# Performance work log

Hardware: AMD Instinct MI355X
Metric: run time of the kernel (lower is better)

Reference implementation:

```python
"""One layer of a chunk-causal hybrid streaming-encoder trunk (Hymba-style parallel head groups).

Inputs:
  x          (BATCH, SEQ, D_MODEL)  residual stream
  p          (DEPTH, BATCH, SEQ, PLE_DIM)  per-layer input embeddings
  positions  (BATCH, SEQ) int32     absolute frame positions (streaming offset + index)
  layer parameters stacked along a leading DEPTH axis
Output:
  (BATCH, SEQ, D_MODEL)

Per layer:
  h = RMSNorm_pre(x)
  [sb_q|sb_k|sb_v|sb_gate|c_q|c_kv|k_rope|mla_gate] = h @ W_in      (one combined input projection)
  group A: stick-breaking attention (strictly causal, no positions)  -> head RMSNorm -> * silu(sb_gate)
  group B: multi-head latent attention, low-rank q / kv, decoupled rotary key,
           block-causal chunk mask                                  -> head RMSNorm -> * silu(mla_gate)
  y = concat(A, B) @ W_out                                          (one output projection)
  x = x + RMSNorm_post(y)                                           (sandwich norm)
  x = x + RMSNorm(p[i] @ W_ple) * sigmoid(x @ W_pg + b_pg)          (per-layer input embedding)
"""
import jax, jax.numpy as jnp
from jax import lax
import numpy as np

D_MODEL = 1024
BATCH = 8
SEQ = 4096
DEPTH = 1

CHUNK = 64
Q_BLOCK = 128

HEAD_DIM = 64
N_SB_HEADS = 8
D_SB = N_SB_HEADS * HEAD_DIM
N_MLA_HEADS = 8
QK_NOPE_DIM = 64
QK_ROPE_DIM = 32
V_HEAD_DIM = 64
Q_LORA_RANK = 256
KV_LORA_RANK = 128
D_MLA = N_MLA_HEADS * V_HEAD_DIM
D_MIX = D_SB + D_MLA
ROPE_THETA = 10000.0
PLE_DIM = 256
EPS = 1e-6

IN_SPLITS = (D_SB, D_SB, D_SB, D_SB, Q_LORA_RANK, KV_LORA_RANK, QK_ROPE_DIM, D_MLA)
D_IN = sum(IN_SPLITS)
IN_SPLIT_IDX = tuple(int(v) for v in np.cumsum(IN_SPLITS)[:-1])


def rms_norm(x, g):
    xf = x.astype(jnp.float32)
    y = xf * lax.rsqrt(jnp.mean(xf * xf, axis=-1, keepdims=True) + EPS)
    return (y * g.astype(jnp.float32)).astype(x.dtype)


def head_rms_norm(o, g):
    B, S, H, d = o.shape
    return rms_norm(o, g.reshape(H, d)).reshape(B, S, H * d)


def to_blocks(a):
    B, S = a.shape[:2]
    return a.reshape(B, S // Q_BLOCK, Q_BLOCK, *a.shape[2:]).swapaxes(0, 1)


def from_blocks(a):
    a = a.swapaxes(0, 1)
    return a.reshape(a.shape[0], a.shape[1] * a.shape[2], *a.shape[3:])


def apply_rope(x, positions):
    half = x.shape[-1] // 2
    freq = ROPE_THETA ** (-jnp.arange(half, dtype=jnp.float32) / half)
    ang = positions.astype(jnp.float32)[..., None] * freq
    ang = ang.reshape(ang.shape[:2] + (1,) * (x.ndim - 3) + (half,))
    cos, sin = jnp.cos(ang).astype(x.dtype), jnp.sin(ang).astype(x.dtype)
    x1, x2 = x[..., :half], x[..., half:]
    return jnp.concatenate([x1 * cos - x2 * sin, x2 * cos + x1 * sin], axis=-1)


def stick_breaking_attention(q, k, v):
    S = k.shape[1]
    scale = HEAD_DIM ** -0.5
    key_idx = jnp.arange(S)

    def block(args):
        b_idx, q_blk = args
        z = jnp.einsum('bqhd,bkhd->bhqk', q_blk, k).astype(jnp.float32) * scale
        t_idx = b_idx * Q_BLOCK + jnp.arange(Q_BLOCK)
        past = key_idx[None, :] < t_idx[:, None]
        log_fail = jnp.where(past, jax.nn.log_sigmoid(-z), 0.0)
        suffix = lax.cumsum(log_fail, axis=3, reverse=True) - log_fail
        w = jnp.where(past, jnp.exp(jax.nn.log_sigmoid(z) + suffix), 0.0)
        return jnp.einsum('bhqk,bkhd->bqhd', w.astype(v.dtype), v)

    out = lax.map(block, (jnp.arange(S // Q_BLOCK), to_blocks(q)))
    return from_blocks(out)


def latent_attention(q_nope, q_rope, k_nope, k_rope, v):
    S = k_nope.shape[1]
    scale = (QK_NOPE_DIM + QK_ROPE_DIM) ** -0.5
    key_chunk = jnp.arange(S) // CHUNK

    def block(args):
        b_idx, qn, qr = args
        z = (jnp.einsum('bqhd,bkhd->bhqk', qn, k_nope)
             + jnp.einsum('bqhr,bkr->bhqk', qr, k_rope)).astype(jnp.float32) * scale
        q_chunk = (b_idx * Q_BLOCK + jnp.arange(Q_BLOCK)) // CHUNK
        visible = key_chunk[None, :] <= q_chunk[:, None]
        z = jnp.where(visible, z, -jnp.inf)
        w = jax.nn.softmax(z, axis=-1)
        return jnp.einsum('bhqk,bkhd->bqhd', w.astype(v.dtype), v)

    out = lax.map(block, (jnp.arange(S // Q_BLOCK), to_blocks(q_nope), to_blocks(q_rope)))
    return from_blocks(out)


def setup_inputs(seed: int = 0) -> dict:
    key = jax.random.key(seed)
    ks = jax.random.split(key, 20)

    def w(k, shape, fan_in):
        return jax.random.normal(k, shape, jnp.float32) * fan_in ** -0.5

    def gain(k, n):
        return 1.0 + 0.05 * jax.random.normal(k, (DEPTH, n), jnp.float32)

    x = jax.random.normal(ks[0], (BATCH, SEQ, D_MODEL), jnp.float32)
    p = jax.random.normal(ks[1], (DEPTH, BATCH, SEQ, PLE_DIM), jnp.float32)
    start = jax.random.randint(ks[2], (BATCH, 1), 0, 4096, dtype=jnp.int32)
    positions = start + jnp.arange(SEQ, dtype=jnp.int32)[None, :]
    return {
        'x': x,
        'p': p,
        'positions': positions,
        'norm_pre_g': gain(ks[3], D_MODEL),
        'w_in': w(ks[4], (DEPTH, D_MODEL, D_IN), D_MODEL),
        'q_norm_g': gain(ks[5], Q_LORA_RANK),
        'w_uq': w(ks[6], (DEPTH, Q_LORA_RANK, N_MLA_HEADS * (QK_NOPE_DIM + QK_ROPE_DIM)), Q_LORA_RANK),
        'kv_norm_g': gain(ks[7], KV_LORA_RANK),
        'w_ukv': w(ks[8], (DEPTH, KV_LORA_RANK, N_MLA_HEADS * (QK_NOPE_DIM + V_HEAD_DIM)), KV_LORA_RANK),
        'sb_out_norm_g': gain(ks[9], D_SB),
        'mla_out_norm_g': gain(ks[10], D_MLA),
        'w_out': w(ks[11], (DEPTH, D_MIX, D_MODEL), D_MIX),
        'norm_post_g': gain(ks[12], D_MODEL),
        'w_ple': w(ks[13], (DEPTH, PLE_DIM, D_MODEL), PLE_DIM),
        'ple_norm_g': gain(ks[14], D_MODEL),
        'w_ple_gate': w(ks[15], (DEPTH, D_MODEL, D_MODEL), D_MODEL),
        'b_ple_gate': 0.02 * jax.random.normal(ks[16], (DEPTH, D_MODEL), jnp.float32),
    }


def reference(x, p, positions, norm_pre_g, w_in, q_norm_g, w_uq, kv_norm_g, w_ukv,
              sb_out_norm_g, mla_out_norm_g, w_out, norm_post_g, w_ple, ple_norm_g,
              w_ple_gate, b_ple_gate):
    B, S, _ = x.shape
    for i in range(DEPTH):
        h = rms_norm(x, norm_pre_g[i])
        proj = h @ w_in[i]
        sb_q, sb_k, sb_v, sb_g, c_q, c_kv, k_rope, mla_g = jnp.split(proj, IN_SPLIT_IDX, axis=-1)

        sb_o = stick_breaking_attention(sb_q.reshape(B, S, N_SB_HEADS, HEAD_DIM),
                                        sb_k.reshape(B, S, N_SB_HEADS, HEAD_DIM),
                                        sb_v.reshape(B, S, N_SB_HEADS, HEAD_DIM))
        sb_y = head_rms_norm(sb_o, sb_out_norm_g[i]) * jax.nn.silu(sb_g)

        q = (rms_norm(c_q, q_norm_g[i]) @ w_uq[i]).reshape(B, S, N_MLA_HEADS, QK_NOPE_DIM + QK_ROPE_DIM)
        q_nope, q_rope = q[..., :QK_NOPE_DIM], apply_rope(q[..., QK_NOPE_DIM:], positions)
        kv = (rms_norm(c_kv, kv_norm_g[i]) @ w_ukv[i]).reshape(B, S, N_MLA_HEADS, QK_NOPE_DIM + V_HEAD_DIM)
        k_nope, v = kv[..., :QK_NOPE_DIM], kv[..., QK_NOPE_DIM:]
        k_rope = apply_rope(k_rope, positions)
        mla_o = latent_attention(q_nope, q_rope, k_nope, k_rope, v)
        mla_y = head_rms_norm(mla_o, mla_out_norm_g[i]) * jax.nn.silu(mla_g)

        y = jnp.concatenate([sb_y, mla_y], axis=-1) @ w_out[i]
        x = x + rms_norm(y, norm_post_g[i])

        ple = rms_norm(p[i] @ w_ple[i], ple_norm_g[i])
        x = x + ple * jax.nn.sigmoid(x @ w_ple_gate[i] + b_ple_gate[i])
    return x
```

## Files before the change

### kernel.hip

```cpp
#include <hip/hip_runtime.h>
#include <cstdio>
#include <cstdint>
#include <cmath>
namespace pg8 {
#define PG8_LAS __attribute__((address_space(3)))
typedef unsigned short bf16_t;
typedef short bf16x8 __attribute__((ext_vector_type(8)));
typedef float f32x4 __attribute__((ext_vector_type(4)));
typedef unsigned u32x4 __attribute__((ext_vector_type(4)));
constexpr int BM = 256, BK = 64, HALF = 128, HTB = HALF * BK * 2  , STAGE_BYTES = 8 * HTB, NXCD = 8, WGM = 8;

__host__ __device__ __forceinline__ int lds_byte(int r, int c) { const int st = (r >> 4) * 2 + (c >> 5), rr = r & 15, cc = c & 31, ob = rr * 64 + cc * 2; return st * 1024 + (ob ^ (((ob >> 9) & 1) << 5)); }
__host__ __device__ __forceinline__ void stage_rc(int b, int& R, int& C) { const int st = b / 1024, sb = b % 1024, swz = sb ^ (((sb >> 9) & 1) << 5); R = (st >> 1) * 16 + swz / 64; C = (st & 1) * 32 + (swz % 64) / 2; }
__host__ __device__ __forceinline__ int perm32(int rho) { const int n = rho >> 4, i = rho & 15; return 8 * (i >> 2) + 4 * n + (i & 3); }

struct Unit { int pm, pn; };
struct Gemm { const bf16_t* A; const bf16_t* Bt; int M, N, K; };

struct StaticOrder {
    int nM, nN, nwg, G, c;
    __host__ __device__ void init(int M, int N, int G_, int c_) { nM = M / BM; nN = N / BM; nwg = nM * nN; G = G_; c = c_; }
    __host__ __device__ bool next(int i, Unit& u) const {
        const long L = (long)i * G + c; if (L >= nwg) return false;
        int wgid = (int)L; { const int q = nwg / NXCD, r = nwg % NXCD, xcd = wgid % NXCD, off = wgid / NXCD; wgid = (xcd < r ? xcd * (q + 1) : r * (q + 1) + (xcd - r) * q) + off; }
// ... 328 lines not shown
#pragma unroll
    for (int d0 = 0; d0 < 2; ++d0) { s16x4 lo[4], hi[4];
#pragma unroll
        for (int ks = 0; ks < 4; ++ks) {
            asm volatile("ds_read_b64_tr_b16 %0,%1 offset:%c2" : "=&v"(lo[ks]) : "v"(vb), "i"(d0 * 4096 + ks * 1024) : "memory");
            asm volatile("ds_read_b64_tr_b16 %0,%1 offset:%c2" : "=&v"(hi[ks]) : "v"(vb), "i"(d0 * 4096 + ks * 1024 + 512) : "memory"); }
        asm volatile("s_waitcnt lgkmcnt(0)" ::: "memory"); __builtin_amdgcn_sched_barrier(0);
#define A_PK(k) (bf16x8){lo[k][0], lo[k][1], lo[k][2], lo[k][3], hi[k][0], hi[k][1], hi[k][2], hi[k][3]}
        o[d0] = __builtin_amdgcn_mfma_f32_32x32x16_bf16(pa0, A_PK(0), o[d0], 0, 0, 0);
        o[d0] = __builtin_amdgcn_mfma_f32_32x32x16_bf16(pa1, A_PK(1), o[d0], 0, 0, 0);
        o[d0] = __builtin_amdgcn_mfma_f32_32x32x16_bf16(pa2, A_PK(2), o[d0], 0, 0, 0);
        o[d0] = __builtin_amdgcn_mfma_f32_32x32x16_bf16(pa3, A_PK(3), o[d0], 0, 0, 0);
#undef A_PK
    }
}
__device__ __forceinline__ float xhalf_sum(float v) { auto rr = __builtin_amdgcn_permlane32_swap(__float_as_uint(v), __float_as_uint(v), false, false); return __uint_as_float(rr[0]) + __uint_as_float(rr[1]); }
__device__ __forceinline__ float xhalf_max(float v) { auto rr = __builtin_amdgcn_permlane32_swap(__float_as_uint(v), __float_as_uint(v), false, false); return fmaxf(__uint_as_float(rr[0]), __uint_as_float(rr[1])); }

template <bool SBK> __device__ __forceinline__ void attn_unit(int b, int h, int qb, const bf16_t* Q, const bf16_t* K, const bf16_t* V, const bf16_t* gate, const float* gnorm, bf16_t* out, int goff, ALAS char* shm) {
    constexpr int DQK = SBK ? 64 : 96, QP = SBK ? 512 : 768, ND0 = DQK / 16;
    const int tid = threadIdx.x, lane = tid & 63, r32 = lane & 31, hi = lane >> 5; const int wid = __builtin_amdgcn_readfirstlane(tid >> 6);
    const long rowbase = (long)b * SEQ; const int q0 = qb * 256;
    const bf16_t* Qw = Q + (rowbase + q0 + wid * 32) * QP + h * DQK;
    const bf16_t* Kh = K + rowbase * QP + h * DQK; const bf16_t* Vh = V + rowbase * 512 + h * 64;
    const unsigned lds0 = (unsigned)(uintptr_t)shm;
    ALAS float* wsf = (ALAS float*)(shm + L_WS) + wid * 64;
    ALAS unsigned* flags = (ALAS unsigned*)(shm + L_FLAG);
    const bf16_t* ksrc = Kh + (long)lane * QP + wid * 8;
    const bf16_t* ksrc2 = Kh + (long)lane * QP + (8 + (wid & 3)) * 8;
    const bf16_t* vsrc = Vh + (long)(16 * (wid & 3) + (lane >> 2)) * 512 + (wid >> 2) * 32 + (lane & 3) * 8;
    const unsigned kdst = lds0 + L_K + wid * 1024, vdst = lds0 + L_V + wid * 1024;
    const int NT = 4 * qb + 4;
    const int tw = 4 * qb + (wid >> 1);
#define A_TILE(i) (SBK ? (NT - 1 - (i)) : (i))
#define A_DMA(i, s) do { const int t_ = A_TILE(i); glds16(ksrc + (long)t_ * 64 * QP, (unsigned)__builtin_amdgcn_readfirstlane(kdst + (s) * KSLOT)); \
        if (!SBK) glds16(ksrc2 + (long)t_ * 64 * QP, (unsigned)__builtin_amdgcn_readfirstlane(kdst + 8192 + (s) * KSLOT)); \
        glds16(vsrc + (long)t_ * 64 * 512, (unsigned)__builtin_amdgcn_readfirstlane(vdst + (s) * VSLOT)); } while (0)
    A_DMA(0, 0); A_DMA(1, 1);
    bf16x8 qr[ND0];
#pragma unroll
    for (int d0 = 0; d0 < ND0; ++d0) qr[d0] = *(const bf16x8*)(Qw + (long)r32 * QP + d0 * 16 + hi * 8);
    f32x16 o[2]; o[0] = f32x16{}; o[1] = f32x16{};
    float m_run = -INFINITY, l_run = 0.f, carry = 0.f;
    const int vb0 = (int)(lds0 + L_V) + ((lane >> 4) & 1) * 32 + (lane & 3) * 8 + (4 * hi + ((lane & 15) >> 2)) * 64;
    int slot = 0;
    for (int i = 0; i < NT; ++i) {
        if (i + 1 < NT) { if (SBK) { A_WAIT_BAR(2); } else { A_WAIT_BAR(3); } } else { A_WAIT_BAR(0); }
        if (SBK && i > 0) {
            const ALAS unsigned* fl = flags + ((i - 1) & 1) * 8; unsigned all = 1u;
#pragma unroll
            for (int w = 0; w < 8; ++w) all &= fl[w];
            if (all) break;
        }
        if (i + 2 < NT) { const int s2 = (slot >= 1) ? slot - 1 : slot + 2; A_DMA(i + 2, s2); }
        const int t = A_TILE(i);
        if (t <= tw) {
            f32x16 p0, p1;
            qkt<ND0>(p0, p1, shm + L_K + slot * KSLOT, qr, r32, hi);
            if (SBK) {
                if (t == tw) { const int qrel = 32 * (wid & 1) + r32;
#pragma unroll
                    for (int r = 0; r < 16; ++r) { const int kv = crow(r, hi); if (kv >= qrel) p0[r] = -INFINITY; if (kv + 32 >= qrel) p1[r] = -INFINITY; } }
                f32x16 s0, s1;
#pragma unroll
                for (int r = 0; r < 16; ++r) {
                    s0[r] = fmaxf(p0[r], 0.f) + __builtin_amdgcn_logf(1.0f + __builtin_amdgcn_exp2f(-fabsf(p0[r])));
                    s1[r] = fmaxf(p1[r], 0.f) + __builtin_amdgcn_logf(1.0f + __builtin_amdgcn_exp2f(-fabsf(p1[r])));
                }
                float lo_[8], up_[8];
#pragma unroll
                for (int i4 = 0; i4 < 8; ++i4) {
                    const float bs = (i4 < 4) ? ((s0[4 * i4] + s0[4 * i4 + 1]) + (s0[4 * i4 + 2] + s0[4 * i4 + 3])) : ((s1[4 * i4 - 16] + s1[4 * i4 - 15]) + (s1[4 * i4 - 14] + s1[4 * i4 - 13]));
                    auto rr = __builtin_amdgcn_permlane32_swap(__float_as_uint(bs), __float_as_uint(bs), false, false);
                    lo_[i4] = __uint_as_float(rr[0]); up_[i4] = __uint_as_float(rr[1]);
                }
                float run = carry;
#pragma unroll
                for (int i4 = 7; i4 >= 0; --i4) {
                    float c = run + (hi == 0 ? up_[i4] : 0.f);
#pragma unroll
                    for (int e = 3; e >= 0; --e) {
                        if (i4 < 4) { c += s0[4 * i4 + e]; p0[4 * i4 + e] = __builtin_amdgcn_exp2f(p0[4 * i4 + e] - c); }
                        else { c += s1[4 * i4 - 16 + e]; p1[4 * i4 - 16 + e] = __builtin_amdgcn_exp2f(p1[4 * i4 - 16 + e] - c); }
                    }
                    run += lo_[i4] + up_[i4];
                }
                carry = run;
            } else {
                float rm = fmaxf(p0[0], p1[0]);
#pragma unroll
                for (int r = 1; r < 16; ++r) rm = fmaxf(rm, fmaxf(p0[r], p1[r]));
                rm = xhalf_max(rm);
                const float m_new = fmaxf(m_run, rm);
                const float alpha = __builtin_amdgcn_exp2f(m_run - m_new);
                float ls = 0.f;
#pragma unroll
                for (int r = 0; r < 16; ++r) { p0[r] = __builtin_amdgcn_exp2f(p0[r] - m_new); p1[r] = __builtin_amdgcn_exp2f(p1[r] - m_new); ls += p0[r] + p1[r]; }
                l_run = l_run * alpha + ls; m_run = m_new;
                if (!__all(alpha == 1.0f)) {
                    if (hi == 0) wsf[r32] = alpha;
#pragma unroll
                    for (int r = 0; r < 16; ++r) { const float f = wsf[crow(r, hi)]; o[0][r] *= f; o[1][r] *= f; }
                }
            }
            u32x4 pw0, pw1, pw2, pw3;
            pw0 = (u32x4){cvtpk(p0[0], p0[1]), cvtpk(p0[2], p0[3]), cvtpk(p0[4], p0[5]), cvtpk(p0[6], p0[7])};
            pw1 = (u32x4){cvtpk(p0[8], p0[9]), cvtpk(p0[10], p0[11]), cvtpk(p0[12], p0[13]), cvtpk(p0[14], p0[15])};
            pw2 = (u32x4){cvtpk(p1[0], p1[1]), cvtpk(p1[2], p1[3]), cvtpk(p1[4], p1[5]), cvtpk(p1[6], p1[7])};
            pw3 = (u32x4){cvtpk(p1[8], p1[9]), cvtpk(p1[10], p1[11]), cvtpk(p1[12], p1[13]), cvtpk(p1[14], p1[15])};
            pv(o, vb0 + slot * VSLOT, __builtin_bit_cast(bf16x8, pw0), __builtin_bit_cast(bf16x8, pw1), __builtin_bit_cast(bf16x8, pw2), __builtin_bit_cast(bf16x8, pw3));
        }
        if (SBK) { const bool done = (t <= tw) && __all(carry > SB_DONE); if (lane == 0) flags[(i & 1) * 8 + wid] = done ? 1u : 0u; }
        slot = (slot == NSLOT - 1) ? 0 : slot + 1;
    }
    A_WAIT_BAR(0);
    float rli[16];
    if (!SBK) {
        const float lt = xhalf_sum(l_run);
        if (hi == 0) wsf[32 + r32] = lt;
#pragma unroll
        for (int r = 0; r < 16; ++r) rli[r] = __builtin_amdgcn_rcpf(wsf[32 + crow(r, hi)]);
    } else {
#pragma unroll
        for (int r = 0; r < 16; ++r) rli[r] = 1.0f;
    }
    ALAS float* stg = (ALAS float*)(shm + L_OST) + wid * 2048;
#pragma unroll
    for (int r = 0; r < 16; ++r) { const int orow = crow(r, hi);
#pragma unroll
        for (int d0 = 0; d0 < 2; ++d0) stg[orow * 64 + d0 * 32 + r32] = o[d0][r] * rli[r]; }
    const long grow0 = rowbase + q0 + wid * 32;
#pragma unroll
    for (int i = 0; i < 4; ++i) {
        const int row = i * 8 + (lane >> 3), ch = lane & 7;
        const f32x4 a = *(const ALAS f32x4*)(stg + row * 64 + ch * 8), c = *(const ALAS f32x4*)(stg + row * 64 + ch * 8 + 4);
        float ss = ((a[0] * a[0] + a[1] * a[1]) + (a[2] * a[2] + a[3] * a[3])) + ((c[0] * c[0] + c[1] * c[1]) + (c[2] * c[2] + c[3] * c[3]));
        ss += __shfl_xor(ss, 1); ss += __shfl_xor(ss, 2); ss += __shfl_xor(ss, 4);
        const float rn = 1.0f / sqrtf(ss * (1.0f / 64.0f) + kEps);
        const size_t off = (size_t)(grow0 + row) * 1024 + goff + h * 64 + ch * 8;
        const u32x4 gv = *(const u32x4*)(gate + off);
        const f32x4 g0 = *(const f32x4*)(gnorm + h * 64 + ch * 8), g1 = *(const f32x4*)(gnorm + h * 64 + ch * 8 + 4);
        float v[8];
#pragma unroll
        for (int e = 0; e < 4; ++e) { v[e] = a[e] * rn * g0[e]; v[4 + e] = c[e] * rn * g1[e]; }
        u32x4 w;
#pragma unroll
        for (int e = 0; e < 4; ++e) { const unsigned gw = gv[e]; w[e] = cvtpk(v[2 * e] * __uint_as_float(gw << 16), v[2 * e + 1] * __uint_as_float(gw & 0xffff0000u)); }
        *(u32x4*)(out + off) = w;
    }
    A_WAIT_BAR(0);
#undef A_TILE
#undef A_DMA
}
}
#include <hip/hip_cooperative_groups.h>
namespace cg = cooperative_groups;
#ifndef MK_N_LAUNCHES
#define MK_N_LAUNCHES 1
#endif
#ifndef REP_MLA
#define REP_MLA 1
#endif
#ifndef REP_SB
#define REP_SB 1
#endif
#ifndef REP_P1
#define REP_P1 1
#endif
#ifndef REP_MISC
#define REP_MISC 1
#endif
#ifndef REP_SYNC
#define REP_SYNC 0
#endif
#ifndef REP_TAIL
#define REP_TAIL 1
#endif
constexpr int NWAVES = 8;
constexpr int N_PHASES = 7;
constexpr int M = 32768, D = 1024, SEQ = 4096, NIN = 2976, NINP = 3072, PLE = 256;
constexpr size_t MiB = 1u << 20;
constexpr size_t WS_A = 0;
constexpr size_t WS_B = 64 * MiB;
constexpr size_t WS_PLE = 128 * MiB;
constexpr size_t WS_SBQ = 192 * MiB, WS_SBK = 224 * MiB, WS_SBV = 256 * MiB;
constexpr size_t WS_MQ = 288 * MiB, WS_MK = 336 * MiB, WS_MV = 384 * MiB;
constexpr size_t WS_PB = 416 * MiB, WS_CQ = 432 * MiB, WS_CKV = 448 * MiB;
constexpr size_t WS_WIN = 464 * MiB;
constexpr size_t WS_WUQ = 470 * MiB;
constexpr size_t WS_WUKV = 471 * MiB;
constexpr size_t WS_WOUT = 472 * MiB;
constexpr size_t WS_WPLE = 474 * MiB;
constexpr size_t WS_WPG = 475 * MiB;
constexpr size_t WS_CS = 477 * MiB;
constexpr size_t WS_RPRE = 481 * MiB;
constexpr size_t WS_RQSS = 482 * MiB;
constexpr size_t WS_RKVSS = 483 * MiB;
constexpr size_t WS_YSS = 484 * MiB;
constexpr size_t WS_PSS = 486 * MiB;
constexpr size_t WS_RY = 488 * MiB, WS_RP = 489 * MiB;
constexpr size_t WS_CTL = 490 * MiB, CTL_ZERO_BYTES = 16384;
constexpr size_t WS_END = 491 * MiB;
constexpr int MISC_OFF = 147456 - 256;
constexpr int LDS_BYTES = 147456;
static_assert(WS_SBK - WS_SBQ == 32 * MiB && WS_SBV - WS_SBK == 32 * MiB, "EpiProj addresses SBK/SBV relative to SBQ");
static_assert(att::L_END <= MISC_OFF && pg8::STAGE_BYTES <= MISC_OFF, "control words");
static_assert(att::L_END <= LDS_BYTES && pg8::STAGE_BYTES <= LDS_BYTES, "LDS map");

typedef unsigned short bf16;
typedef unsigned v4u __attribute__((ext_vector_type(4)));
typedef unsigned v2u __attribute__((ext_vector_type(2)));
typedef float f32x4 __attribute__((ext_vector_type(4)));
#define LAS __attribute__((address_space(3)))
__device__ __forceinline__ unsigned f2bf(float f) { unsigned u = __builtin_bit_cast(unsigned, f); return (u + 0x7fffu + ((u >> 16) & 1u)) >> 16; }
__device__ __forceinline__ unsigned pk2(float lo, float hi) { return f2bf(lo) | (f2bf(hi) << 16); }
__device__ __forceinline__ float wave_sum(float v) {
#pragma unroll
    for (int o = 1; o < 64; o <<= 1) v += __shfl_xor(v, o);
    return v;
}
__device__ __forceinline__ void transpose_item(const float* W, int K, int N, bf16* WT, int ldk, const float* gain, LAS float* scr, int item, int lane) {
    const int nblk = N / 32, kb = item / nblk, nb = item % nblk, k0 = 64 * kb, n0 = 32 * nb;
#pragma unroll 8
    for (int i = 0; i < 32; ++i) { const int kk = 2 * i + (lane >> 5); const float gk = gain ? gain[k0 + kk] : 1.0f; scr[kk * 33 + (lane & 31)] = W[(size_t)(k0 + kk) * N + n0 + (lane & 31)] * gk; }
    asm volatile("s_waitcnt lgkmcnt(0)" ::: "memory");
    const int c = lane & 7;
#pragma unroll
    for (int j = 0; j < 4; ++j) { const int n = (lane >> 3) + 8 * j; const LAS float* s = scr + (8 * c) * 33 + n;
        v4u o; o.x = pk2(s[0 * 33], s[1 * 33]); o.y = pk2(s[2 * 33], s[3 * 33]); o.z = pk2(s[4 * 33], s[5 * 33]); o.w = pk2(s[6 * 33], s[7 * 33]);
        *(v4u*)(WT + (size_t)(n0 + n) * ldk + k0 + 8 * c) = o; }
    asm volatile("s_waitcnt lgkmcnt(0)" ::: "memory");
}

#define XB_TMO      128
#define XB_XCNT(j)  (256  + 64 * (j))
#define XB_XSUB(j)  (1280 + 64 * (j))
#define XB_XGEN(j)  (2304 + 64 * (j))
#define XB_TOP      3328
#define XB_TOPGEN   3392
#define XCD_BAR_WORDS 3456
#define XB_SPIN_CAP (1u << 18)

__device__ __forceinline__ unsigned xb_ld(unsigned* p)              { return __hip_atomic_load(p, __ATOMIC_RELAXED, __HIP_MEMORY_SCOPE_AGENT); }
__device__ __forceinline__ unsigned xb_add(unsigned* p, unsigned v) { return __hip_atomic_fetch_add(p, v, __ATOMIC_RELAXED, __HIP_MEMORY_SCOPE_AGENT); }
__device__ __forceinline__ unsigned xb_xcc_id() { return (unsigned)__builtin_amdgcn_s_getreg((3 << 11) | 20) & 0xFu; }
#define XB_SPIN(cond, bar) do { unsigned _sp = 0; while (cond) { __builtin_amdgcn_s_sleep(1); \
    if ((++_sp & 255u) == 0u) { if (xb_ld(&(bar)[XB_TMO])) break; if (_sp > XB_SPIN_CAP) { atomicAdd(&(bar)[XB_TMO], 1u); break; } } } } while (0)

struct XcdBarrier {
    unsigned* bar; unsigned x;
    volatile LAS unsigned* st;
};

__device__ __forceinline__ XcdBarrier xcd_barrier_post(unsigned* bar, volatile LAS unsigned* st) {
    XcdBarrier b; b.bar = bar; b.x = xb_xcc_id(); b.st = st;
    if (threadIdx.x == 0) (void)xb_add(&bar[XB_XCNT(b.x)], 1u);
    return b;
}
__device__ __forceinline__ void xcd_barrier_complete(unsigned* bar, unsigned x, unsigned& nloc, unsigned& nx) {
    const unsigned G = gridDim.x * gridDim.y * gridDim.z;
    unsigned sum, cnt, mine, sp = 0u;
    for (;;) {
        sum = 0u; cnt = 0u; mine = 0u;
#pragma unroll
        for (unsigned j = 0; j < 16; ++j) { const unsigned c = xb_ld(&bar[XB_XCNT(j)]); sum += c; cnt += (c > 0u) ? 1u : 0u; mine = (j == x) ? c : mine; }
        if (sum == G) break;
        __builtin_amdgcn_s_sleep(1);
        if ((++sp & 255u) == 0u) { if (xb_ld(&bar[XB_TMO])) break; if (sp > XB_SPIN_CAP) { atomicAdd(&bar[XB_TMO], 1u); break; } }
    }
    nloc = mine > 0u ? mine : 1u; nx = cnt > 0u ? cnt : 1u;
}

__device__ __forceinline__ void xcd_barrier(const XcdBarrier& b) {
    asm volatile("s_waitcnt vmcnt(0)" ::: "memory");
    __syncthreads();
    if (threadIdx.x == 0) {
        unsigned* bar = b.bar;
        __builtin_amdgcn_s_waitcnt(0);
        unsigned nloc = b.st[0], nx = b.st[1];
        if (nloc == 0u) { xcd_barrier_complete(bar, b.x, nloc, nx); b.st[0] = nloc; b.st[1] = nx; }
        const unsigned old = xb_add(&bar[XB_XSUB(b.x)], 1u);
        const unsigned gen = old / nloc;
        if (old + 1u == (gen + 1u) * nloc) {
            __builtin_amdgcn_fence(__ATOMIC_RELEASE, "agent");
            asm volatile("s_waitcnt vmcnt(0)" ::: "memory");
            const unsigned og = xb_add(&bar[XB_TOP], 1u);
            const unsigned tg = og / nx;
            if (og + 1u == (tg + 1u) * nx) xb_add(&bar[XB_TOPGEN], 1u);
            else XB_SPIN(xb_ld(&bar[XB_TOPGEN]) == tg, bar);
            __builtin_amdgcn_fence(__ATOMIC_ACQUIRE, "agent");
            xb_add(&bar[XB_XGEN(b.x)], 1u);
            asm volatile("s_waitcnt vmcnt(0)" ::: "memory");
        } else {
            XB_SPIN(xb_ld(&bar[XB_XGEN(b.x)]) == gen, bar);
            __builtin_amdgcn_fence(__ATOMIC_ACQUIRE, "agent");
            asm volatile("s_waitcnt vmcnt(0)" ::: "memory");
        }
    }
    __syncthreads();
}

static_assert(XCD_BAR_WORDS * 4 <= (int)CTL_ZERO_BYTES, "barrier words inside the memset");
__device__ __forceinline__ int opq(int v) { asm volatile("" : "+s"(v)); return v; }
struct Args { const float* in[17]; const int* pos; float* out; unsigned char* ws; int ph_lo, ph_hi; };

__global__ void __launch_bounds__(NWAVES * 64, 2) fwd_kernel(Args args) {
    extern __shared__ __attribute__((aligned(16))) unsigned char lds[];
    const int tid = threadIdx.x, lane = tid & 63, wave = __builtin_amdgcn_readfirstlane(tid >> 6);
    const int G = gridDim.x; const int bx = blockIdx.x; const int vcu = (G % 8 == 0) ? (bx % 8) * (G / 8) + bx / 8 : bx;
    unsigned char* ws = args.ws;
    const float* x = args.in[0]; const float* pin = args.in[1];
    const float* g_pre = args.in[3]; const float* w_in = args.in[4]; const float* g_q = args.in[5]; const float* w_uq = args.in[6]; const float* g_kv = args.in[7]; const float* w_ukv = args.in[8];
    const float* g_sb = args.in[9]; const float* g_mla = args.in[10]; const float* w_out = args.in[11]; const float* g_post = args.in[12]; const float* w_ple = args.in[13]; const float* g_ple = args.in[14];
    const float* w_pg = args.in[15]; const float* b_pg = args.in[16];
    bf16* XB = (bf16*)(ws + WS_A); bf16* MIX = (bf16*)(ws + WS_A); bf16* X1B = (bf16*)(ws + WS_A);
    bf16* GATE = (bf16*)(ws + WS_B); bf16* YB = (bf16*)(ws + WS_B); bf16* PLEB = (bf16*)(ws + WS_PLE);
    bf16* SBQ = (bf16*)(ws + WS_SBQ); bf16* SBK = (bf16*)(ws + WS_SBK); bf16* SBV = (bf16*)(ws + WS_SBV);
    bf16* MQ = (bf16*)(ws + WS_MQ); bf16* MK = (bf16*)(ws + WS_MK); bf16* MV = (bf16*)(ws + WS_MV);
    bf16* PB = (bf16*)(ws + WS_PB); bf16* CQ = (bf16*)(ws + WS_CQ); bf16* CKV = (bf16*)(ws + WS_CKV);
    bf16* WIN = (bf16*)(ws + WS_WIN); bf16* WUQ = (bf16*)(ws + WS_WUQ); bf16* WUKV = (bf16*)(ws + WS_WUKV); bf16* WOUT = (bf16*)(ws + WS_WOUT); bf16* WPLE = (bf16*)(ws + WS_WPLE); bf16* WPG = (bf16*)(ws + WS_WPG);
    float* CS = (float*)(ws + WS_CS); float* RPRE = (float*)(ws + WS_RPRE); float* RQSS = (float*)(ws + WS_RQSS); float* RKVSS = (float*)(ws + WS_RKVSS);
    float* YSS = (float*)(ws + WS_YSS); float* PSS = (float*)(ws + WS_PSS); float* RY = (float*)(ws + WS_RY); float* RP = (float*)(ws + WS_RP);
    const int lo = args.ph_lo, hi = args.ph_hi;
#define IN(k) (lo <= (k) && (k) < hi)
#define SEAM(k) do { if (IN(k) && IN((k) + 1)) { xcd_barrier(bar); } } while (0)
    if (lo < 0) cg::this_grid().sync();
    volatile LAS unsigned* MISC = (volatile LAS unsigned*)((LAS unsigned char*)lds + MISC_OFF);
    if (tid < 8) MISC[tid] = 0u;
    __syncthreads();
    XcdBarrier bar; bar.bar = (unsigned*)(ws + WS_CTL); bar.x = 0; bar.st = nullptr;
    if (hi - lo > 1) bar = xcd_barrier_post((unsigned*)(ws + WS_CTL), MISC);
    const int gw = vcu * NWAVES + wave, NGW = G * NWAVES;

    for (int rep0 = 0; rep0 < REP_MISC; ++rep0)
    if (IN(0)) {
        LAS float* scr = (LAS float*)((LAS unsigned char*)lds + wave * 16384);
        constexpr int I_IN = 16 * 93, I_UQ = 4 * 24, I_UKV = 2 * 32, I_OUT = 16 * 32, I_PLE = 4 * 32, I_PG = 16 * 32;
        constexpr int NITEMS = I_IN + I_UQ + I_UKV + I_OUT + I_PLE + I_PG;
        for (int it = gw; it < NITEMS; it += NGW) {
            int r = it;
            if (r < I_IN) { transpose_item(w_in, 1024, NIN, WIN, 1024, g_pre, scr, r, lane); continue; } r -= I_IN;
            if (r < I_UQ) { transpose_item(w_uq, 256, 768, WUQ, 256, g_q, scr, r, lane); continue; } r -= I_UQ;
            if (r < I_UKV) { transpose_item(w_ukv, 128, 1024, WUKV, 256, g_kv, scr, r, lane); continue; } r -= I_UKV;
            if (r < I_OUT) { transpose_item(w_out, 1024, 1024, WOUT, 1024, nullptr, scr, r, lane); continue; } r -= I_OUT;
            if (r < I_PLE) { transpose_item(w_ple, 256, 1024, WPLE, 256, nullptr, scr, r, lane); continue; } r -= I_PLE;
            transpose_item(w_pg, 1024, 1024, WPG, 1024, nullptr, scr, r, lane);
        }
        const int gt = vcu * (NWAVES * 64) + tid, NGT = G * NWAVES * 64;
        for (int i = gt; i < (NINP - NIN) * 1024 / 8; i += NGT) *(v4u*)(WIN + (size_t)NIN * 1024 + (size_t)i * 8) = (v4u){0u, 0u, 0u, 0u};
        for (int i = gt; i < 1024 * 128 / 8; i += NGT) { const int n = i / 16, c = i % 16; *(v4u*)(WUKV + (size_t)n * 256 + 128 + c * 8) = (v4u){0u, 0u, 0u, 0u}; }
        for (int i = gt; i < M * 16; i += NGT) {
            const int row = i >> 4, k = i & 15;
            const float freq = exp2f(-(float)k * 0.8304820237218407f);
            const float ang = (float)args.pos[row] * freq;
            double tt = (double)ang * 0.15915494309189535; tt -= __builtin_rint(tt);
            const float tf = (float)tt;
            CS[(size_t)i * 2] = __builtin_amdgcn_cosf(tf); CS[(size_t)i * 2 + 1] = __builtin_amdgcn_sinf(tf);
        }
        for (int m = gw; m < M; m += NGW) {
            const f32x4* xr = (const f32x4*)(x + (size_t)m * D) + lane; f32x4 v[4]; float s = 0.f;
#pragma unroll
            for (int j = 0; j < 4; ++j) { v[j] = xr[64 * j]; s += (v[j][0] * v[j][0] + v[j][1] * v[j][1]) + (v[j][2] * v[j][2] + v[j][3] * v[j][3]); }
            s = wave_sum(s);
            if (lane == 0) RPRE[m] = 1.0f / sqrtf(s * (1.0f / D) + 1e-6f);
            v2u* o8 = (v2u*)(XB + (size_t)m * D) + lane;
#pragma unroll
            for (int j = 0; j < 4; ++j) o8[64 * j] = (v2u){pk2(v[j][0], v[j][1]), pk2(v[j][2], v[j][3])};
        }
        for (int i = gt; i < M * PLE / 4; i += NGT) { const f32x4 v = *((const f32x4*)pin + i); *((v2u*)PB + i) = (v2u){pk2(v[0], v[1]), pk2(v[2], v[3])}; }
    }
    SEAM(0);

    if (IN(1)) {
        { pg8::Gemm g{XB, WIN, M, NINP, 1024}; pg8::StaticOrder S; S.init(M, NINP, G, bx);
          pg8::EpiProj E{SBQ, SBK, SBV, GATE, CQ, CKV, MK, RQSS, RKVSS, RPRE, CS};
          pg8::gemm_phase<pg8::EpiProj, pg8::StaticOrder, true, true>((PG8_LAS unsigned char*)lds, g, S, E); }
#if REP_P1 > 1
        { pg8::Gemm g{XB, WIN, M, NINP, 1024}; pg8::StaticOrder S; S.init(M, NINP, G, bx);
          pg8::EpiProj E{SBQ, SBK, SBV, GATE, CQ, CKV, MK, RQSS, RKVSS, RPRE, CS};
          pg8::gemm_phase<pg8::EpiProj, pg8::StaticOrder, true, true>((PG8_LAS unsigned char*)lds, g, S, E); }
#endif
        { pg8::Gemm g{PB, WPLE, M, 1024, opq(256)}; pg8::StaticOrder S; S.init(M, 1024, G, bx);
          pg8::EpiStat E{PLEB, PSS};
          pg8::gemm_phase<pg8::EpiStat, pg8::StaticOrder, true, true>((PG8_LAS unsigned char*)lds, g, S, E); }
#if REP_MISC > 1
        { pg8::Gemm g{PB, WPLE, M, 1024, opq(256)}; pg8::StaticOrder S; S.init(M, 1024, G, bx);
          pg8::EpiStat E{PLEB, PSS};
          pg8::gemm_phase<pg8::EpiStat, pg8::StaticOrder, true, true>((PG8_LAS unsigned char*)lds, g, S, E); }
#endif
    }
    SEAM(1);

    if (IN(2)) {
        { pg8::Gemm g{CQ, WUQ, M, 768, opq(256)}; pg8::StaticOrder S; S.init(M, 768, G, bx);
          pg8::EpiQ E{MQ, RQSS, CS};
          pg8::gemm_phase<pg8::EpiQ, pg8::StaticOrder, true, true>((PG8_LAS unsigned char*)lds, g, S, E); }
        { pg8::Gemm g{CKV, WUKV, M, 1024, opq(256)}; pg8::StaticOrder S; S.init(M, 1024, G, bx);
          pg8::EpiKV E{MK, MV, RKVSS};
          pg8::gemm_phase<pg8::EpiKV, pg8::StaticOrder, true, true>((PG8_LAS unsigned char*)lds, g, S, E); }
#if REP_MISC > 1
        { pg8::Gemm g{CQ, WUQ, M, 768, opq(256)}; pg8::StaticOrder S; S.init(M, 768, G, bx);
          pg8::EpiQ E{MQ, RQSS, CS};
          pg8::gemm_phase<pg8::EpiQ, pg8::StaticOrder, true, true>((PG8_LAS unsigned char*)lds, g, S, E); }
        { pg8::Gemm g{CKV, WUKV, M, 1024, opq(256)}; pg8::StaticOrder S; S.init(M, 1024, G, bx);
          pg8::EpiKV E{MK, MV, RKVSS};
          pg8::gemm_phase<pg8::EpiKV, pg8::StaticOrder, true, true>((PG8_LAS unsigned char*)lds, g, S, E); }
#endif
    }
    SEAM(2);

    if (IN(3)) {
        __attribute__((address_space(3))) char* shm = (__attribute__((address_space(3))) char*)lds;
        for (int rep = 0; rep < REP_MLA; ++rep)
        for (int idx = vcu; idx < 1024; idx += G) {
            const int j = idx >> 8, v = idx & 255, bh = v >> 2, s = v & 3;
            const int qb = (j == 0) ? 15 - s : (j == 1) ? s : (j == 2) ? 8 + s : 7 - s;
            att::attn_unit<false>(bh >> 3, bh & 7, qb, MQ, MK, MV, GATE, g_mla, MIX, 512, shm);
        }
        for (int rep = 0; rep < REP_SB; ++rep)
        for (int idx = vcu; idx < 1024; idx += G) {
            const int bh = idx >> 4, qb = idx & 15;
            att::attn_unit<true>(bh >> 3, bh & 7, qb, SBQ, SBK, SBV, GATE, g_sb, MIX, 0, shm);
        }
    }
    SEAM(3);
    for (int rs_ = 0; rs_ < REP_SYNC; ++rs_) xcd_barrier(bar);

    if (IN(4)) {
        {
        pg8::Gemm g{MIX, WOUT, M, 1024, 1024}; pg8::StaticOrder S; S.init(M, 1024, G, bx);
        pg8::EpiStat E{YB, YSS};
        pg8::gemm_phase<pg8::EpiStat, pg8::StaticOrder, true, true>((PG8_LAS unsigned char*)lds, g, S, E);
        }
#if REP_TAIL > 1
        {
        pg8::Gemm g{MIX, WOUT, M, 1024, 1024}; pg8::StaticOrder S; S.init(M, 1024, G, bx);
        pg8::EpiStat E{YB, YSS};
        pg8::gemm_phase<pg8::EpiStat, pg8::StaticOrder, true, true>((PG8_LAS unsigned char*)lds, g, S, E);
        }
#endif
    }
    SEAM(4);

    if (IN(5)) {
        for (int rep = 0; rep < REP_TAIL; ++rep)
        for (int m = gw; m < M; m += NGW) {
            float sv = (lane < 16) ? YSS[(size_t)m * 16 + lane] : ((lane < 32) ? PSS[(size_t)m * 16 + lane - 16] : 0.f);
            sv += __shfl_xor(sv, 1); sv += __shfl_xor(sv, 2); sv += __shfl_xor(sv, 4); sv += __shfl_xor(sv, 8);
            const float sy = __shfl(sv, 0), sp = __shfl(sv, 16);
            const float ry = 1.0f / sqrtf(sy * (1.0f / 1024.0f) + 1e-6f), rp = 1.0f / sqrtf(sp * (1.0f / 1024.0f) + 1e-6f);
            if (lane == 0) { RY[m] = ry; RP[m] = rp; }
            const f32x4* xr = (const f32x4*)(x + (size_t)m * D) + lane; const v2u* yr = (const v2u*)(YB + (size_t)m * D) + lane; const f32x4* gr = (const f32x4*)g_post + lane;
            v2u* o8 = (v2u*)(X1B + (size_t)m * D) + lane;
#pragma unroll
            for (int j = 0; j < 4; ++j) { const f32x4 xv = xr[64 * j], gv = gr[64 * j]; const v2u yw = yr[64 * j];
                const float y0 = __uint_as_float(yw.x << 16), y1 = __uint_as_float(yw.x & 0xffff0000u), y2 = __uint_as_float(yw.y << 16), y3 = __uint_as_float(yw.y & 0xffff0000u);
                o8[64 * j] = (v2u){pk2(xv[0] + y0 * ry * gv[0], xv[1] + y1 * ry * gv[1]), pk2(xv[2] + y2 * ry * gv[2], xv[3] + y3 * ry * gv[3])}; }
        }
    }
    SEAM(5);

    if (IN(6)) {
        {
        pg8::Gemm g{X1B, WPG, M, 1024, 1024}; pg8::StaticOrder S; S.init(M, 1024, G, bx);
        pg8::EpiFinal E{x, YB, PLEB, RY, RP, g_post, g_ple, b_pg, args.out};
        pg8::gemm_phase<pg8::EpiFinal, pg8::StaticOrder, true, true>((PG8_LAS unsigned char*)lds, g, S, E);
        }
#if REP_TAIL > 1
        {
        pg8::Gemm g{X1B, WPG, M, 1024, 1024}; pg8::StaticOrder S; S.init(M, 1024, G, bx);
        pg8::EpiFinal E{x, YB, PLEB, RY, RP, g_post, g_ple, b_pg, args.out};
        pg8::gemm_phase<pg8::EpiFinal, pg8::StaticOrder, true, true>((PG8_LAS unsigned char*)lds, g, S, E);
        }
#endif
    }
#undef IN
#undef SEAM
}

extern "C" void kernel_launch(void* const* d_in, const int* in_sizes, int n_in, void* d_out, int out_size, void* d_ws, size_t ws_size, hipStream_t stream) {
    static int grid = 0;
    if (grid == 0) {
        if (n_in != 17 || out_size != M * D || ws_size < WS_END) { fprintf(stderr, "kernel_launch: unexpected shapes (n_in %d, out %d, ws %zu); nothing launched\n", n_in, out_size, ws_size); grid = -1; return; }
        int dev = 0, cus = 0, per_cu = 0;
        if (hipGetDevice(&dev) != hipSuccess || hipDeviceGetAttribute(&cus, hipDeviceAttributeMultiprocessorCount, dev) != hipSuccess) { grid = -1; return; }
        if (hipFuncSetAttribute((const void*)fwd_kernel, hipFuncAttributeMaxDynamicSharedMemorySize, LDS_BYTES) != hipSuccess) { fprintf(stderr, "kernel_launch: hipFuncSetAttribute failed\n"); grid = -1; return; }
        if (hipOccupancyMaxActiveBlocksPerMultiprocessor(&per_cu, (const void*)fwd_kernel, NWAVES * 64, LDS_BYTES) != hipSuccess || per_cu < 1) { fprintf(stderr, "kernel_launch: occupancy query says %d blocks per CU\n", per_cu); per_cu = 1; }
        (void)hipGetLastError();
        grid = cus * 1;
    }
    if (grid < 0) return;
    if (hipMemsetAsync((char*)d_ws + WS_CTL, 0, CTL_ZERO_BYTES, stream) != hipSuccess) { fprintf(stderr, "kernel_launch: hipMemsetAsync failed\n"); return; }
    Args a{};
    for (int i = 0; i < 17; ++i) a.in[i] = (const float*)d_in[i];
    a.pos = (const int*)d_in[2]; a.out = (float*)d_out; a.ws = (unsigned char*)d_ws;
#if MK_N_LAUNCHES == 1
    a.ph_lo = 0; a.ph_hi = N_PHASES;
    void* kargs[] = {&a};
    hipError_t e = hipLaunchCooperativeKernel((const void*)fwd_kernel, dim3(grid), dim3(NWAVES * 64), kargs, LDS_BYTES, stream);
    if (e != hipSuccess) fprintf(stderr, "kernel_launch: cooperative launch failed: %s (grid %d)\n", hipGetErrorString(e), grid);
#else
    for (int li = 0; li < N_PHASES; ++li) { a.ph_lo = li; a.ph_hi = li + 1; hipLaunchKernelGGL(fwd_kernel, dim3(grid), dim3(NWAVES * 64), LDS_BYTES, stream, a); }
#endif
}
```

Baseline: 1.168 ms.

## Add specialized MLA attention unit with lazy rescaling and staggered wave pipeline

Replaces the generic attention unit for the latent-attention group with a dedicated kernel. It uses a triple-buffered K / quad-buffered V DMA pipeline and splits the waves into two groups offset by half a stage, so QK MFMA and softmax/PV work interleave across groups. The running max is only updated when a tile exceeds the current max by a threshold, which skips most rescaling of the output accumulators. This adds code complexity and relies on the threshold staying numerically safe in bf16/fp32.

```diff
diff --git a/kernel.hip b/kernel.hip
--- a/kernel.hip
+++ b/kernel.hip
@@ -504,6 +504,113 @@
 #undef A_TILE
 #undef A_DMA
 }
+
+constexpr int M_K = 0, M_V = NSLOT * KSLOT, M_WS = M_V + 4 * VSLOT, M_END = M_WS + 8 * 64 * 4;
+constexpr float MLA_THR = 8.0f;
+#define A_BAR_L() asm volatile("s_waitcnt lgkmcnt(0)\n\ts_barrier" ::: "memory")
+__device__ __forceinline__ void mla_unit(int b, int h, int qb, const bf16_t* Q, const bf16_t* K, const bf16_t* V, const bf16_t* gate, const float* gnorm, bf16_t* out, int goff, ALAS char* shm) {
+    constexpr int QP = 768, ND0 = 6;
+    const int tid = threadIdx.x, lane = tid & 63, r32 = lane & 31, hi = lane >> 5; const int wid = __builtin_amdgcn_readfirstlane(tid >> 6);
+    const int grp = wid >> 2;
+    const long rowbase = (long)b * SEQ; const int q0 = qb * 256;
+    const bf16_t* Qw = Q + (rowbase + q0 + wid * 32) * QP + h * 96;
+    const bf16_t* Kh = K + rowbase * QP + h * 96; const bf16_t* Vh = V + rowbase * 512 + h * 64;
+    const unsigned lds0 = (unsigned)(uintptr_t)shm;
+    ALAS float* wsf = (ALAS float*)(shm + M_WS) + wid * 64;
+    const bf16_t* ksrc = Kh + (long)lane * QP + wid * 8;
+    const bf16_t* ksrc2 = Kh + (long)lane * QP + (8 + (wid & 3)) * 8;
+    const bf16_t* vsrc = Vh + (long)(16 * (wid & 3) + (lane >> 2)) * 512 + (wid >> 2) * 32 + (lane & 3) * 8;
+    const unsigned kdst = lds0 + M_K + wid * 1024, vdst = lds0 + M_V + wid * 1024;
+    const int NT = 4 * qb + 4, tw = 4 * qb + (wid >> 1);
+#define M_DMA(t_) do { const int tt_ = (t_); const int ks_ = tt_ % 3, vs_ = tt_ & 3; glds16(ksrc + (long)tt_ * 64 * QP, (unsigned)__builtin_amdgcn_readfirstlane(kdst + ks_ * KSLOT)); \
+        glds16(ksrc2 + (long)tt_ * 64 * QP, (unsigned)__builtin_amdgcn_readfirstlane(kdst + 8192 + ks_ * KSLOT)); \
+        glds16(vsrc + (long)tt_ * 64 * 512, (unsigned)__builtin_amdgcn_readfirstlane(vdst + vs_ * VSLOT)); } while (0)
+    M_DMA(0); M_DMA(1);
+    bf16x8 qr[ND0];
+#pragma unroll
+    for (int d0 = 0; d0 < ND0; ++d0) qr[d0] = *(const bf16x8*)(Qw + (long)r32 * QP + d0 * 16 + hi * 8);
+    f32x16 o[2]; o[0] = f32x16{}; o[1] = f32x16{};
+    f32x16 negm = f32x16{}; f32x16 p0 = f32x16{}, p1 = f32x16{};
+    u32x4 pw0 = {0u, 0u, 0u, 0u}, pw1 = pw0, pw2 = pw0, pw3 = pw0;
+    float m_hat = 0.f, l_run = 0.f; bool need = false;
+    const int vb0 = (int)(lds0 + M_V) + ((lane >> 4) & 1) * 32 + (lane & 3) * 8 + (4 * hi + ((lane & 15) >> 2)) * 64;
+#define M_BAR_EVEN(t_) do { if ((t_) + 1 < NT) { A_WAIT_BAR(3); } else { A_WAIT_BAR(0); } if ((t_) + 2 < NT) M_DMA((t_) + 2); } while (0)
+#define M_STAGE_A(t_, PVON, QKON) do { const int ta_ = (t_); \
+        if (PVON) { \
+            if (need) { _Pragma("unroll") for (int r = 0; r < 16; ++r) { const float f = wsf[crow(r, hi)]; o[0][r] *= f; o[1][r] *= f; } } \
+            pv(o, vb0 + ((ta_ - 1) & 3) * VSLOT, __builtin_bit_cast(bf16x8, pw0), __builtin_bit_cast(bf16x8, pw1), __builtin_bit_cast(bf16x8, pw2), __builtin_bit_cast(bf16x8, pw3)); } \
+        if (QKON) { const ALAS char* kb = shm + M_K + (ta_ % 3) * KSLOT + hi * 1024 + r32 * 16; \
+            _Pragma("unroll") for (int d0 = 0; d0 < ND0; ++d0) { \
+                const bf16x8 b0 = *(const ALAS bf16x8*)(kb + d0 * 2048); const bf16x8 b1 = *(const ALAS bf16x8*)(kb + d0 * 2048 + 512); \
+                p0 = __builtin_amdgcn_mfma_f32_32x32x16_bf16(b0, qr[d0], d0 == 0 ? negm : p0, 0, 0, 0); \
+                p1 = __builtin_amdgcn_mfma_f32_32x32x16_bf16(b1, qr[d0], d0 == 0 ? negm : p1, 0, 0, 0); } } } while (0)
+#define M_STAGE_B(t_, ON) do { const int tb_ = (t_); if (ON) { \
+        float a0 = fmaxf(fmaxf(p0[0], p0[1]), p1[0]), a1 = fmaxf(fmaxf(p0[2], p0[3]), p1[1]); a0 = fmaxf(fmaxf(a0, p1[2]), p1[3]); \
+        _Pragma("unroll") for (int r = 4; r < 16; r += 4) { a0 = fmaxf(fmaxf(a0, p0[r]), p0[r + 1]); a1 = fmaxf(fmaxf(a1, p0[r + 2]), p0[r + 3]); a0 = fmaxf(fmaxf(a0, p1[r]), p1[r + 1]); a1 = fmaxf(fmaxf(a1, p1[r + 2]), p1[r + 3]); } \
+        const float rm = xhalf_max(fmaxf(a0, a1)); \
+        need = false; \
+        if (tb_ == 0 || __any(rm > MLA_THR)) { \
+            const float dl = (tb_ == 0) ? rm : fmaxf(rm, 0.f); \
+            m_hat += dl; \
+            _Pragma("unroll") for (int r = 0; r < 16; ++r) { p0[r] -= dl; p1[r] -= dl; } \
+            _Pragma("unroll") for (int r = 0; r < 16; ++r) negm[r] = -m_hat; \
+            if (tb_ > 0) { const float f = __builtin_amdgcn_exp2f(-dl); l_run *= f; if (hi == 0) wsf[r32] = f; need = true; } } \
+        float ls0 = 0.f, ls1 = 0.f; \
+        _Pragma("unroll") for (int r = 0; r < 16; ++r) { p0[r] = __builtin_amdgcn_exp2f(p0[r]); p1[r] = __builtin_amdgcn_exp2f(p1[r]); ls0 += p0[r]; ls1 += p1[r]; } \
+        l_run += ls0 + ls1; \
+        pw0 = (u32x4){cvtpk(p0[0], p0[1]), cvtpk(p0[2], p0[3]), cvtpk(p0[4], p0[5]), cvtpk(p0[6], p0[7])}; \
+        pw1 = (u32x4){cvtpk(p0[8], p0[9]), cvtpk(p0[10], p0[11]), cvtpk(p0[12], p0[13]), cvtpk(p0[14], p0[15])}; \
+        pw2 = (u32x4){cvtpk(p1[0], p1[1]), cvtpk(p1[2], p1[3]), cvtpk(p1[4], p1[5]), cvtpk(p1[6], p1[7])}; \
+        pw3 = (u32x4){cvtpk(p1[8], p1[9]), cvtpk(p1[10], p1[11]), cvtpk(p1[12], p1[13]), cvtpk(p1[14], p1[15])}; } } while (0)
+    const int tmain = NT - 4;
+    if (grp == 0) {
+        M_BAR_EVEN(0); M_STAGE_A(0, false, (0 < tmain || 0 <= tw)); A_BAR_L(); M_STAGE_B(0, (0 < tmain || 0 <= tw));
+        int t = 1;
+        for (; t < tmain; ++t) { M_BAR_EVEN(t); M_STAGE_A(t, true, true); A_BAR_L(); M_STAGE_B(t, true); }
+        for (; t <= NT; ++t) { M_BAR_EVEN(t); M_STAGE_A(t, (t - 1 <= tw), (t < NT && t <= tw)); A_BAR_L(); M_STAGE_B(t, (t < NT && t <= tw)); }
+    } else {
+        M_BAR_EVEN(0); A_BAR_L(); M_STAGE_A(0, false, (0 < tmain || 0 <= tw));
+        M_BAR_EVEN(1); M_STAGE_B(0, (0 < tmain || 0 <= tw)); A_BAR_L(); M_STAGE_A(1, (0 <= tw), (1 < tmain || (1 < NT && 1 <= tw)));
+        int t = 2;
+        for (; t < tmain; ++t) { M_BAR_EVEN(t); M_STAGE_B(t - 1, true); A_BAR_L(); M_STAGE_A(t, true, true); }
+        for (; t <= NT; ++t) { M_BAR_EVEN(t); M_STAGE_B(t - 1, (t - 1 <= tw)); A_BAR_L(); M_STAGE_A(t, (t - 1 <= tw), (t < NT && t <= tw)); }
+    }
+#undef M_BAR_EVEN
+#undef M_STAGE_A
+#undef M_STAGE_B
+    A_WAIT_BAR(0);
+    const float lt = xhalf_sum(l_run);
+    if (hi == 0) wsf[32 + r32] = lt;
+    float rli[16];
+#pragma unroll
+    for (int r = 0; r < 16; ++r) rli[r] = __builtin_amdgcn_rcpf(wsf[32 + crow(r, hi)]);
+    ALAS float* stg = (ALAS float*)shm + wid * 2048;
+#pragma unroll
+    for (int r = 0; r < 16; ++r) { const int orow = crow(r, hi);
+#pragma unroll
+        for (int d0 = 0; d0 < 2; ++d0) stg[orow * 64 + d0 * 32 + r32] = o[d0][r] * rli[r]; }
+    const long grow0 = rowbase + q0 + wid * 32;
+#pragma unroll
+    for (int i = 0; i < 4; ++i) {
+        const int row = i * 8 + (lane >> 3), ch = lane & 7;
+        const f32x4 a = *(const ALAS f32x4*)(stg + row * 64 + ch * 8), c = *(const ALAS f32x4*)(stg + row * 64 + ch * 8 + 4);
+        float ss = ((a[0] * a[0] + a[1] * a[1]) + (a[2] * a[2] + a[3] * a[3])) + ((c[0] * c[0] + c[1] * c[1]) + (c[2] * c[2] + c[3] * c[3]));
+        ss += __shfl_xor(ss, 1); ss += __shfl_xor(ss, 2); ss += __shfl_xor(ss, 4);
+        const float rn = 1.0f / sqrtf(ss * (1.0f / 64.0f) + kEps);
+        const size_t off = (size_t)(grow0 + row) * 1024 + goff + h * 64 + ch * 8;
+        const u32x4 gv = *(const u32x4*)(gate + off);
+        const f32x4 g0 = *(const f32x4*)(gnorm + h * 64 + ch * 8), g1 = *(const f32x4*)(gnorm + h * 64 + ch * 8 + 4);
+        float v[8];
+#pragma unroll
+        for (int e = 0; e < 4; ++e) { v[e] = a[e] * rn * g0[e]; v[4 + e] = c[e] * rn * g1[e]; }
+        u32x4 w;
+#pragma unroll
+        for (int e = 0; e < 4; ++e) { const unsigned gw = gv[e]; w[e] = cvtpk(v[2 * e] * __uint_as_float(gw << 16), v[2 * e + 1] * __uint_as_float(gw & 0xffff0000u)); }
+        *(u32x4*)(out + off) = w;
+    }
+    A_WAIT_BAR(0);
+#undef M_DMA
+}
 }
 #include <hip/hip_cooperative_groups.h>
 namespace cg = cooperative_groups;
@@ -557,6 +664,7 @@
 constexpr int LDS_BYTES = 147456;
 static_assert(WS_SBK - WS_SBQ == 32 * MiB && WS_SBV - WS_SBK == 32 * MiB, "EpiProj addresses SBK/SBV relative to SBQ");
 static_assert(att::L_END <= MISC_OFF && pg8::STAGE_BYTES <= MISC_OFF, "control words");
+static_assert(att::M_END <= MISC_OFF, "LDS map");
 static_assert(att::L_END <= LDS_BYTES && pg8::STAGE_BYTES <= LDS_BYTES, "LDS map");
 
 typedef unsigned short bf16;
@@ -767,7 +875,7 @@
         for (int idx = vcu; idx < 1024; idx += G) {
             const int j = idx >> 8, v = idx & 255, bh = v >> 2, s = v & 3;
             const int qb = (j == 0) ? 15 - s : (j == 1) ? s : (j == 2) ? 8 + s : 7 - s;
-            att::attn_unit<false>(bh >> 3, bh & 7, qb, MQ, MK, MV, GATE, g_mla, MIX, 512, shm);
+            att::mla_unit(bh >> 3, bh & 7, qb, MQ, MK, MV, GATE, g_mla, MIX, 512, shm);
         }
         for (int rep = 0; rep < REP_SB; ++rep)
         for (int idx = vcu; idx < 1024; idx += G) {
```

Result: faster. 1.101 ms (-5.8%).
